# Performance work log

Measured on AMD Instinct MI355X. Metric: run time of the kernel, lower is better.

## Reference

```python
"""Hybrid decoder layer with parallel head groups (Hymba-style integration).

Layer (repeated DEPTH times, separate parameters per layer):
  h = h + 1/2 * SwiGLU_1(RMSNorm(h))                         # macaron first half-step FFN
  h = h + W_out [ DiffAttn(RMSNorm(h)) || FoX(RMSNorm(h)) ]  # parallel head groups
  h = h + 1/2 * SwiGLU_2(RMSNorm(h))                         # macaron second half-step FFN
Final RMSNorm. 16 learned meta tokens are prepended before the first layer and
dropped from the output.

Inputs:  x (BATCH, SEQ, D_MODEL) float32, per-layer parameters stacked on a
         leading DEPTH axis, meta_tokens (N_META, D_MODEL).
Output:  (BATCH, SEQ, D_MODEL).
"""
import math
import jax, jax.numpy as jnp
from jax import lax
import numpy as np

D_MODEL = 1024
BATCH = 4
SEQ = 8192
DEPTH = 1

N_META = 16
BLOCK = 128
N_PAD = BLOCK - N_META
D_MIX = D_MODEL
DIFF_WIDTH = D_MIX // 2
DIFF_V_DIM = 128
DIFF_QK_DIM = DIFF_V_DIM // 2
DIFF_HEADS = DIFF_WIDTH // DIFF_V_DIM
FOX_WIDTH = D_MIX - DIFF_WIDTH
FOX_HEAD_DIM = 64
FOX_HEADS = FOX_WIDTH // FOX_HEAD_DIM
ROPE_DIMS = DIFF_QK_DIM // 4
ROPE_THETA = 500000.0
D_FF = ((8 * D_MODEL // 3 + 255) // 256) * 256
RMS_EPS = 1e-6
SUBLN_EPS = 1e-5
NEG_INF = -1e30
DIFF_Q_COLS = DIFF_HEADS * 2 * DIFF_QK_DIM
DIFF_K_COLS = DIFF_HEADS * 2 * DIFF_QK_DIM
DIFF_V_COLS = DIFF_HEADS * DIFF_V_DIM
FOX_Q_COLS = FOX_HEADS * FOX_HEAD_DIM
FOX_K_COLS = FOX_HEADS * FOX_HEAD_DIM
FOX_V_COLS = FOX_HEADS * FOX_HEAD_DIM
FOX_F_COLS = FOX_HEADS
IN_COLS = DIFF_Q_COLS + DIFF_K_COLS + DIFF_V_COLS + FOX_Q_COLS + FOX_K_COLS + FOX_V_COLS + FOX_F_COLS
SPLITS = list(np.cumsum([DIFF_Q_COLS, DIFF_K_COLS, DIFF_V_COLS, FOX_Q_COLS, FOX_K_COLS, FOX_V_COLS]))


def lambda_init_fn(layer_idx):
    return 0.8 - 0.6 * math.exp(-0.3 * layer_idx)


def rmsnorm(x, g, eps=RMS_EPS):
    xf = x.astype(jnp.float32)
    y = xf * lax.rsqrt(jnp.mean(xf * xf, axis=-1, keepdims=True) + eps)
    return (y * g.astype(jnp.float32)).astype(x.dtype)


def swiglu(x, w_gate_up, w_down):
    g, u = jnp.split(x @ w_gate_up, 2, axis=-1)
    return (jax.nn.silu(g) * u) @ w_down


def apply_partial_rope(t, cos, sin):
    tf = t.astype(jnp.float32)
    half = ROPE_DIMS // 2
    x1 = tf[..., :half]
    x2 = tf[..., half:ROPE_DIMS]
    rot = jnp.concatenate([x1 * cos - x2 * sin, x2 * cos + x1 * sin, tf[..., ROPE_DIMS:]], axis=-1)
    return rot.astype(t.dtype)


def hybrid_mixer(hn, w_in, b_forget, lam_q1, lam_k1, lam_q2, lam_k2, subln_g, w_out, lambda_init):
    B, L, _ = hn.shape
    Lp = L + N_PAD
    n_blocks = Lp // BLOCK
    proj = hn @ w_in
    dq, dk, dv, fq, fk, fv, fl = jnp.split(proj, SPLITS, axis=-1)
    pad = lambda t: jnp.pad(t, ((0, 0), (N_PAD, 0), (0, 0)))

    pos = (jnp.arange(Lp, dtype=jnp.int32) - N_PAD).astype(jnp.float32)
    inv_freq = jnp.power(ROPE_THETA, -jnp.arange(0, ROPE_DIMS, 2, dtype=jnp.float32) / ROPE_DIMS)
    ang = pos[:, None] * inv_freq[None, :]
    cos = jnp.cos(ang)[None, :, None, None, :]
    sin = jnp.sin(ang)[None, :, None, None, :]

    dq = apply_partial_rope(pad(dq).reshape(B, Lp, DIFF_HEADS, 2, DIFF_QK_DIM), cos, sin).transpose(0, 2, 3, 1, 4)
    dk = apply_partial_rope(pad(dk).reshape(B, Lp, DIFF_HEADS, 2, DIFF_QK_DIM), cos, sin).transpose(0, 2, 3, 1, 4)
    dv = pad(dv).reshape(B, Lp, DIFF_HEADS, DIFF_V_DIM).transpose(0, 2, 1, 3)
    lam = (jnp.exp(jnp.sum(lam_q1.astype(jnp.float32) * lam_k1.astype(jnp.float32)))
           - jnp.exp(jnp.sum(lam_q2.astype(jnp.float32) * lam_k2.astype(jnp.float32)))
           + lambda_init)

    fq = pad(fq).reshape(B, Lp, FOX_HEADS, FOX_HEAD_DIM).transpose(0, 2, 1, 3)
    fk = pad(fk).reshape(B, Lp, FOX_HEADS, FOX_HEAD_DIM).transpose(0, 2, 1, 3)
    fv = pad(fv).reshape(B, Lp, FOX_HEADS, FOX_HEAD_DIM).transpose(0, 2, 1, 3)
    log_f = jax.nn.log_sigmoid(fl.astype(jnp.float32) + b_forget.astype(jnp.float32))
    log_f = jnp.pad(log_f, ((0, 0), (N_PAD, 0), (0, 0)))
    cum = jnp.cumsum(log_f, axis=1).transpose(0, 2, 1)

    diff_scale = DIFF_QK_DIM ** -0.5
    fox_scale = FOX_HEAD_DIM ** -0.5
    kidx = jnp.arange(Lp, dtype=jnp.int32)

    def block(i):
        start = i * BLOCK
        qidx = start + jnp.arange(BLOCK, dtype=jnp.int32)
        valid = (kidx[None, :] <= qidx[:, None]) & (kidx[None, :] >= N_PAD)
        q_d = lax.dynamic_slice_in_dim(dq, start, BLOCK, axis=3)
        s_d = jnp.einsum('bhcqd,bhckd->bhcqk', q_d, dk, preferred_element_type=jnp.float32) * diff_scale
        p_d = jax.nn.softmax(jnp.where(valid, s_d, NEG_INF), axis=-1)
        a_d = p_d[:, :, 0] - lam * p_d[:, :, 1]
        o_d = jnp.einsum('bhqk,bhkd->bhqd', a_d.astype(dv.dtype), dv)
        o_d = rmsnorm(o_d, subln_g, SUBLN_EPS) * (1.0 - lambda_init)
        q_f = lax.dynamic_slice_in_dim(fq, start, BLOCK, axis=2)
        c_q = lax.dynamic_slice_in_dim(cum, start, BLOCK, axis=2)
        s_f = (jnp.einsum('bhqd,bhkd->bhqk', q_f, fk, preferred_element_type=jnp.float32) * fox_scale
               + c_q[..., :, None] - cum[..., None, :])
        p_f = jax.nn.softmax(jnp.where(valid, s_f, NEG_INF), axis=-1)
        o_f = jnp.einsum('bhqk,bhkd->bhqd', p_f.astype(fv.dtype), fv)
        return jnp.concatenate([
            o_d.transpose(0, 2, 1, 3).reshape(B, BLOCK, DIFF_WIDTH),
            o_f.transpose(0, 2, 1, 3).reshape(B, BLOCK, FOX_WIDTH)], axis=-1)

    outs = lax.map(block, jnp.arange(n_blocks, dtype=jnp.int32))
    o = outs.transpose(1, 0, 2, 3).reshape(B, Lp, D_MIX)[:, N_PAD:]
    return o @ w_out


def setup_inputs(seed: int = 0) -> dict:
    key = jax.random.key(seed)
    ks = jax.random.split(key, 20)
    f32 = jnp.float32
    nrm = lambda k, shape, scale: jax.random.normal(k, shape, f32) * scale
    gain = lambda k, shape: 1.0 + 0.02 * jax.random.normal(k, shape, f32)
    return {
        "x": jax.random.normal(ks[0], (BATCH, SEQ, D_MODEL), f32),
        "meta_tokens": nrm(ks[1], (N_META, D_MODEL), 1.0),
        "ffn1_norm_g": gain(ks[2], (DEPTH, D_MODEL)),
        "ffn1_w_gate_up": nrm(ks[3], (DEPTH, D_MODEL, 2 * D_FF), D_MODEL ** -0.5),
        "ffn1_w_down": nrm(ks[4], (DEPTH, D_FF, D_MODEL), D_FF ** -0.5),
        "mix_norm_g": gain(ks[5], (DEPTH, D_MODEL)),
        "w_in": nrm(ks[6], (DEPTH, D_MODEL, IN_COLS), D_MODEL ** -0.5),
        "b_forget": 1.0 + 0.1 * jax.random.normal(ks[7], (DEPTH, FOX_HEADS), f32),
        "lam_q1": nrm(ks[8], (DEPTH, DIFF_QK_DIM), 0.1),
        "lam_k1": nrm(ks[9], (DEPTH, DIFF_QK_DIM), 0.1),
        "lam_q2": nrm(ks[10], (DEPTH, DIFF_QK_DIM), 0.1),
        "lam_k2": nrm(ks[11], (DEPTH, DIFF_QK_DIM), 0.1),
        "diff_subln_g": gain(ks[12], (DEPTH, DIFF_V_DIM)),
        "w_out": nrm(ks[13], (DEPTH, D_MIX, D_MODEL), D_MIX ** -0.5),
        "ffn2_norm_g": gain(ks[14], (DEPTH, D_MODEL)),
        "ffn2_w_gate_up": nrm(ks[15], (DEPTH, D_MODEL, 2 * D_FF), D_MODEL ** -0.5),
        "ffn2_w_down": nrm(ks[16], (DEPTH, D_FF, D_MODEL), D_FF ** -0.5),
        "final_norm_g": gain(ks[17], (D_MODEL,)),
    }


def reference(x, meta_tokens, ffn1_norm_g, ffn1_w_gate_up, ffn1_w_down, mix_norm_g, w_in, b_forget,
              lam_q1, lam_k1, lam_q2, lam_k2, diff_subln_g, w_out, ffn2_norm_g, ffn2_w_gate_up,
              ffn2_w_down, final_norm_g):
    B = x.shape[0]
    meta = jnp.broadcast_to(meta_tokens.astype(x.dtype)[None], (B, N_META, D_MODEL))
    h = jnp.concatenate([meta, x], axis=1)
    for layer in range(DEPTH):
        h = h + 0.5 * swiglu(rmsnorm(h, ffn1_norm_g[layer]), ffn1_w_gate_up[layer], ffn1_w_down[layer])
        h = h + hybrid_mixer(rmsnorm(h, mix_norm_g[layer]), w_in[layer], b_forget[layer],
                             lam_q1[layer], lam_k1[layer], lam_q2[layer], lam_k2[layer],
                             diff_subln_g[layer], w_out[layer], lambda_init_fn(layer))
        h = h + 0.5 * swiglu(rmsnorm(h, ffn2_norm_g[layer]), ffn2_w_gate_up[layer], ffn2_w_down[layer])
    return rmsnorm(h, final_norm_g)[:, N_META:]
```

## Files before the change

kernel.hip:

```cpp
#include <hip/hip_runtime.h>
#include <hip/hip_cooperative_groups.h>
namespace cg = cooperative_groups;
#include <cstdio>
#include <cstdint>

typedef unsigned short bf16_t;
typedef unsigned u32x4 __attribute__((ext_vector_type(4)));
typedef float f32x4 __attribute__((ext_vector_type(4)));
#define LAS __attribute__((address_space(3)))

constexpr int D = 1024, BATCH = 4, SEQ = 8192, NMETA = 16, NPAD = 240, REAL0 = 256, LP = 8448, TP = BATCH * LP;
constexpr int DFF = 2816, NGU = 2 * DFF, NIN = 3080, NINP = 3328;
constexpr int QKW = 2048;
constexpr float RMS_EPS = 1e-6f, SUBLN_EPS = 1e-5f, LAMBDA_INIT = 0.2f;
constexpr float QSCALE = 0.18033688011112042f;
constexpr float LOG2E = 1.4426950408889634f;
constexpr float NEGBIG = -1e30f;

constexpr size_t MiB = 1u << 20;
constexpr size_t WS_CTL = 0;
constexpr size_t WS_AT0 = 64 * 1024, WS_ACTT = 128 * 1024, WS_H1T = 320 * 1024, WS_SSQM = 384 * 1024;
constexpr size_t WS_SSQ = 1 * MiB;
constexpr size_t WS_LOGF = 4 * MiB;
constexpr size_t WS_CUM = 6 * MiB;
// ... 73 lines not shown
        for (int j = 0; j < 4; ++j) { v[j] = src ? *((const f32x4*)src + lane + 64 * j) : (f32x4){0.f, 0.f, 0.f, 0.f}; u[j] = src2 ? *((const f32x4*)src2 + lane + 64 * j) : (f32x4){0.f, 0.f, 0.f, 0.f}; }
#pragma unroll
        for (int j = 0; j < 4; ++j) { s += (v[j].x * v[j].x + v[j].y * v[j].y) + (v[j].z * v[j].z + v[j].w * v[j].w); s2 += (u[j].x * u[j].x + u[j].y * u[j].y) + (u[j].z * u[j].z + u[j].w * u[j].w); }
        s = wave_sum(s); s2 = wave_sum(s2);
        unsigned long long* o8 = (unsigned long long*)(HB + (size_t)row * D) + lane;
#pragma unroll
        for (int j = 0; j < 4; ++j) o8[64 * j] = (unsigned long long)pk2(v[j].x, v[j].y) | ((unsigned long long)pk2(v[j].z, v[j].w) << 32);
        if (lane < 4) ssq[(size_t)lane * TP + row] = (lane == 0) ? s : 0.f;
        if (has2) {
            unsigned long long* p8 = (unsigned long long*)(HB + (size_t)row2 * D) + lane;
#pragma unroll
            for (int j = 0; j < 4; ++j) p8[64 * j] = (unsigned long long)pk2(u[j].x, u[j].y) | ((unsigned long long)pk2(u[j].z, u[j].w) << 32);
            if (lane < 4) ssq[(size_t)lane * TP + row2] = (lane == 0) ? s2 : 0.f;
        }
    }
    float* rope = (float*)(ws + WS_ROPE);
    for (int e = gw * 64 + lane; e < (NMETA + SEQ) * 8; e += NGW * 64) {
        const int pos = e >> 3, i = e & 7;
        const double invf = (i == 0) ? 1.0 : (i == 1) ? 0.19392274474868576 : (i == 2) ? 0.03760603093086393 : (i == 3) ? 0.007292664737217109 :
                            (i == 4) ? 0.001414213562373095 : (i == 5) ? 0.0002742481756762073 : (i == 6) ? 5.318295896944988e-05 : 1.031338537721246e-05;
        double rev = (double)pos * invf * 0.15915494309189535; rev -= floor(rev);
        const float rf = (float)rev;
        rope[2 * e] = __builtin_amdgcn_cosf(rf); rope[2 * e + 1] = __builtin_amdgcn_sinf(rf);
    }
    if (gw >= 8 && gw < 8 + NMETA) {
        const int r = gw - 8; const float* src = P.in[1] + (size_t)r * D; const float* g1 = P.in[2]; float* AT0 = (float*)(ws + WS_AT0);
        float v[16]; float sq = 0.f;
#pragma unroll
        for (int j = 0; j < 16; ++j) { v[j] = src[lane + 64 * j]; sq += v[j] * v[j]; }
        const float rs = rsqrtf(wave_sum(sq) * (1.0f / D) + RMS_EPS);
#pragma unroll
        for (int j = 0; j < 16; ++j) { const int k = lane + 64 * j; AT0[k * 16 + r] = v[j] * rs * g1[k]; }
        if (lane == 0) ((float*)(ws + WS_SSQM))[r] = 0.f;
    }
    if (gw == 0) {
        const float a = wave_sum(P.in[8][lane] * P.in[9][lane]), b = wave_sum(P.in[10][lane] * P.in[11][lane]);
        if (lane == 0) { ((float*)(ws + WS_CTL))[0] = expf(a) - expf(b) + LAMBDA_INIT; ((unsigned*)(ws + WS_CTL))[16] = 0u; }
        if (lane < 8) ((unsigned*)(ws + WS_CTL))[64 + 64 * lane] = 0u;
    }
}

__device__ __forceinline__ void zero_pad_kv(unsigned char* ws, int gw, int NGW, int lane) {
    {
        float* logf = (float*)(ws + WS_LOGF); bf16_t* QKz = (bf16_t*)(ws + WS_BIG); bf16_t* VTz = (bf16_t*)(ws + WS_VT);
        for (int e = gw * 64 + lane; e < BATCH * NPAD * 8; e += NGW * 64) { const int b = e / (NPAD * 8), o = e % (NPAD * 8); logf[(size_t)b * LP * 8 + o] = 0.f; }
        for (int e = gw * 64 + lane; e < BATCH * 48 * (QKW / 8); e += NGW * 64) { const int b = e / (48 * (QKW / 8)), o = e % (48 * (QKW / 8)); *(u32x4*)(QKz + ((size_t)b * LP + 192) * QKW + (size_t)o * 8) = (u32x4){0u, 0u, 0u, 0u}; }
        for (int e = gw * 64 + lane; e < BATCH * 1024 * 6; e += NGW * 64) { const int bv = e / 6, o = e % 6; *(u32x4*)(VTz + (size_t)bv * LP + 192 + o * 8) = (u32x4){0u, 0u, 0u, 0u}; }
    }
}

__device__ __forceinline__ float row_rstd(const float* ssq, int row) { return rsqrtf(ssq[row] * (1.0f / D) + RMS_EPS); }

struct EpiSwiglu {
    const float* ssq; bf16_t* ACT;
    __device__ __forceinline__ void operator()(int row, int col, const F8& v, const F8& w, float rstd) const {
        float a[8];
#pragma unroll
        for (int j = 0; j < 8; ++j) { const float g = v.v[j] * rstd, u = w.v[j] * rstd; a[j] = g * u * __builtin_amdgcn_rcpf(1.f + __builtin_amdgcn_exp2f(-LOG2E * g)); }
        u32x4 o; o.x = pk2(a[0], a[1]); o.y = pk2(a[2], a[3]); o.z = pk2(a[4], a[5]); o.w = pk2(a[6], a[7]);
        *(u32x4*)(ACT + (size_t)row * DFF + col) = o;
    }
};
struct EpiResid {
    const Params* P; int from_x; float scale; float* H; bf16_t* HB; const bf16_t* HBin;
    __device__ __forceinline__ F8 load(int row, int col) const {
        F8 r;
        if (from_x) { const float* src = h0_row(*P, row); f32x4 b0 = {0.f, 0.f, 0.f, 0.f}, b1 = b0; if (src) { b0 = *(const f32x4*)(src + col); b1 = *(const f32x4*)(src + col + 4); }
            r.v[0] = b0.x; r.v[1] = b0.y; r.v[2] = b0.z; r.v[3] = b0.w; r.v[4] = b1.x; r.v[5] = b1.y; r.v[6] = b1.z; r.v[7] = b1.w; }
        else { const u32x4 w = *(const u32x4*)(HBin + (size_t)row * D + col);
            r.v[0] = bflo(w.x); r.v[1] = bfhi(w.x); r.v[2] = bflo(w.y); r.v[3] = bfhi(w.y); r.v[4] = bflo(w.z); r.v[5] = bfhi(w.z); r.v[6] = bflo(w.w); r.v[7] = bfhi(w.w); }
        return r;
    }
    __device__ __forceinline__ float finish(int row, int col, const F8& v, const F8& bs) const {
        f32x4 h0 = {bs.v[0] + scale * v.v[0], bs.v[1] + scale * v.v[1], bs.v[2] + scale * v.v[2], bs.v[3] + scale * v.v[3]};
        f32x4 h1 = {bs.v[4] + scale * v.v[4], bs.v[5] + scale * v.v[5], bs.v[6] + scale * v.v[6], bs.v[7] + scale * v.v[7]};
        if (H) { *(f32x4*)(H + (size_t)row * D + col) = h0; *(f32x4*)(H + (size_t)row * D + col + 4) = h1; }
        if (HB) { u32x4 o; o.x = pk2(h0.x, h0.y); o.y = pk2(h0.z, h0.w); o.z = pk2(h1.x, h1.y); o.w = pk2(h1.z, h1.w); *(u32x4*)(HB + (size_t)row * D + col) = o; }
        return (h0.x * h0.x + h0.y * h0.y) + (h0.z * h0.z + h0.w * h0.w) + (h1.x * h1.x + h1.y * h1.y) + (h1.z * h1.z + h1.w * h1.w);
    }
    __device__ __forceinline__ float operator()(int row, int col, const F8& v) const { return finish(row, col, v, load(row, col)); }
};
struct EpiInproj {
    const float* rope; const float* bforget; bf16_t* QK; bf16_t* VT; float* logf;
    __device__ __forceinline__ void operator()(int row, int col, const F8& v, const F8& w) const {
        const int b = row / LP, p = row % LP;
        if (col < 1024 || (col >= 1536 && col < 2560)) {
            float a[8]; int dst;
#pragma unroll
            for (int j = 0; j < 8; ++j) a[j] = v.v[j];
            if (col < 1024) {
                const int d = col & 63;
                if (d < 16 && p >= NPAD) {
                    const float* cs = rope + (size_t)(p - NPAD) * 16;
#pragma unroll
                    for (int j = 0; j < 8; ++j) { const float c = cs[2 * j], s = cs[2 * j + 1]; a[j] = (d < 8) ? v.v[j] * c - w.v[j] * s : v.v[j] * c + w.v[j] * s; }
                }
                if (col < 512) {
#pragma unroll
                    for (int j = 0; j < 8; ++j) a[j] *= QSCALE;
                }
                dst = col;
            } else {
                if (col < 2048) {
#pragma unroll
                    for (int j = 0; j < 8; ++j) a[j] *= QSCALE;
                }
                dst = col - 512;
            }
            u32x4 o; o.x = pk2(a[0], a[1]); o.y = pk2(a[2], a[3]); o.z = pk2(a[4], a[5]); o.w = pk2(a[6], a[7]);
            *(u32x4*)(QK + (size_t)row * QKW + dst) = o;
        } else if (col < 3072) {
            const int vcol = (col < 1536) ? col - 1024 : col - 2560 + 512;
            bf16_t* dstp = VT + ((size_t)b * 1024 + vcol) * LP + p;
#pragma unroll
            for (int j = 0; j < 8; ++j) dstp[(size_t)j * LP] = (bf16_t)f2bf(v.v[j]);
        } else if (col == 3072) {
            f32x4 o0, o1; float r[8];
#pragma unroll
            for (int j = 0; j < 8; ++j) { const float x = v.v[j] + bforget[j]; r[j] = (p >= NPAD) ? (fminf(x, 0.f) - log1pf(__expf(-fabsf(x)))) : 0.f; }
            o0 = (f32x4){r[0], r[1], r[2], r[3]}; o1 = (f32x4){r[4], r[5], r[6], r[7]};
            *(f32x4*)(logf + (size_t)row * 8) = o0; *(f32x4*)(logf + (size_t)row * 8 + 4) = o1;
        }
    }
};

template <int MODE  >
__global__ void __launch_bounds__(256) naive_gemm(Params P, const bf16_t* A, const bf16_t* Bt, int K, int norm_in, int norm_out, int from_x, float scale, int writeHB) {
    const int row = blockIdx.x * 256 + threadIdx.x;
    const int c16 = blockIdx.y * 16;
    int n0;
    if (MODE == 0) { const int pn = c16 >> 7, c = c16 & 127; n0 = pn * 256 + c; } else n0 = c16;
    constexpr int NACC = (MODE == 0) ? 32 : 16;
    float acc[NACC];
#pragma unroll
    for (int i = 0; i < NACC; ++i) acc[i] = 0.f;
    const bf16_t* ap = A + (size_t)row * K;
    for (int k = 0; k < K; k += 8) {
        const u32x4 av = *(const u32x4*)(ap + k);
        float a[8] = {bflo(av.x), bfhi(av.x), bflo(av.y), bfhi(av.y), bflo(av.z), bfhi(av.z), bflo(av.w), bfhi(av.w)};
#pragma unroll
        for (int i = 0; i < NACC; ++i) {
            const int n = n0 + (i & 15) + ((i >> 4) << 7);
            const u32x4 bv = *(const u32x4*)(Bt + (size_t)n * K + k);
            acc[i] += a[0] * bflo(bv.x) + a[1] * bfhi(bv.x) + a[2] * bflo(bv.y) + a[3] * bfhi(bv.y) + a[4] * bflo(bv.z) + a[5] * bfhi(bv.z) + a[6] * bflo(bv.w) + a[7] * bfhi(bv.w);
        }
    }
    float* ssq = (float*)(P.ws + WS_SSQ);
    if (MODE == 0) {
        const float rstd = row_rstd(ssq + (size_t)norm_in * TP, row);
        EpiSwiglu E{nullptr, (bf16_t*)(P.ws + WS_BIG)};
        F8 g0, g1, u0, u1;
#pragma unroll
        for (int j = 0; j < 8; ++j) { g0.v[j] = acc[j]; g1.v[j] = acc[8 + j]; u0.v[j] = acc[16 + j]; u1.v[j] = acc[24 + j]; }
        E(row, c16, g0, u0, rstd); E(row, c16 + 8, g1, u1, rstd);
    } else if (MODE == 1) {
        EpiResid E{&P, from_x, scale, (float*)(P.ws + WS_H), writeHB ? (bf16_t*)P.out : nullptr};
        F8 v0, v1;
#pragma unroll
        for (int j = 0; j < 8; ++j) { v0.v[j] = acc[j]; v1.v[j] = acc[8 + j]; }
        const float s = E(row, c16, v0) + E(row, c16 + 8, v1);
        atomicAdd(ssq + (size_t)norm_out * TP + row, s);
    } else {
        const float rstd = row_rstd(ssq + (size_t)norm_in * TP, row);
        EpiInproj E{(const float*)(P.ws + WS_ROPE), P.in[7], (bf16_t*)(P.ws + WS_BIG), (bf16_t*)(P.ws + WS_VT), (float*)(P.ws + WS_LOGF)};
        F8 v0, v1;
#pragma unroll
// ... 356 lines not shown
}


__device__ __forceinline__ void gates_rows(const Params& P, int widx, int nw, int lane) {
    typedef short bf16x8 __attribute__((ext_vector_type(8))); typedef float f32x16 __attribute__((ext_vector_type(16)));
    const bf16_t* HB = (const bf16_t*)P.out; const bf16_t* WG = (const bf16_t*)(P.ws + WS_WIN) + (size_t)3072 * D;
    const float* ssq1 = (const float*)(P.ws + WS_SSQ) + TP; float* logf = (float*)(P.ws + WS_LOGF); const float* bfg = P.in[7];
    const int ql = lane & 31, hi = lane >> 5;
    for (int t = widx; t < 1024; t += nw) {
        const int lt = t >> 3, row0 = (lt + (lt >> 5) + 1) * 256 + (t & 7) * 32;
        const bf16_t* ap = WG + (size_t)ql * D + 8 * hi; const bf16_t* bp = HB + (size_t)(row0 + ql) * D + 8 * hi;
        f32x16 acc;
#pragma unroll
        for (int r = 0; r < 16; ++r) acc[r] = 0.f;
#pragma unroll 16
        for (int ks = 0; ks < 64; ++ks) { const bf16x8 a = *(const bf16x8*)(ap + 16 * ks), b = *(const bf16x8*)(bp + 16 * ks); acc = __builtin_amdgcn_mfma_f32_32x32x16_bf16(a, b, acc, 0, 0, 0); }
        const int row = row0 + ql; const float rstd = row_rstd(ssq1, row);
        f32x4 o;
#pragma unroll
        for (int j = 0; j < 4; ++j) { const float x = acc[j] * rstd + bfg[4 * hi + j]; o[j] = fminf(x, 0.f) - log1pf(__expf(-fabsf(x))); }
        *(f32x4*)(logf + (size_t)row * 8 + 4 * hi) = o;
    }
}

struct LiveOrder {
    pg8::StaticOrder S;
    __device__ void init(int N, int G, int c) { S.init(128 * 256, N, G, c); }
    __device__ bool next(int i, pg8::Unit& u) const { if (!S.next(i, u)) return false; u.pm = u.pm + (u.pm >> 5) + 1; return true; }
    __device__ __forceinline__ void a_ready(const pg8::Unit&) const {}
    __device__ __forceinline__ void done(const pg8::Unit&) const {}
};
__device__ __forceinline__ F8 acc8(const f32x4 (&acc)[2][2][4][2], int ai, int bj, int m) {
    F8 r; const f32x4 a = acc[ai][bj][m][0], b = acc[ai][bj][m][1];
    r.v[0] = a[0]; r.v[1] = a[1]; r.v[2] = a[2]; r.v[3] = a[3]; r.v[4] = b[0]; r.v[5] = b[1]; r.v[6] = b[2]; r.v[7] = b[3]; return r;
}
struct PgSwiglu {
    static constexpr bool PERM = true, AFTER_DRAIN = false;
    const float* ssq_in; bf16_t* ACT;
    __device__ __forceinline__ void operator()(const f32x4 (&acc)[2][2][4][2], const pg8::Unit& u, int wr, int wc, int fr, int fq) const {
        const EpiSwiglu E{nullptr, ACT};
        const int col = u.pn * 128 + wc * 32 + 8 * fq;
        float rs[2][4];
#pragma unroll
        for (int ai = 0; ai < 2; ++ai)
#pragma unroll
            for (int m = 0; m < 4; ++m) rs[ai][m] = ssq_in[u.pm * 256 + ai * 128 + wr * 64 + m * 16 + fr];
#pragma unroll
        for (int ai = 0; ai < 2; ++ai)
#pragma unroll
            for (int m = 0; m < 4; ++m) rs[ai][m] = rsqrtf(rs[ai][m] * (1.0f / D) + RMS_EPS);
#pragma unroll
        for (int ai = 0; ai < 2; ++ai)
#pragma unroll
            for (int m = 0; m < 4; ++m) { const int row = u.pm * 256 + ai * 128 + wr * 64 + m * 16 + fr;
                E(row, col, acc8(acc, ai, 0, m), acc8(acc, ai, 1, m), rs[ai][m]); }
    }
};
struct PgResid {
    static constexpr bool PERM = true, AFTER_DRAIN = false;
    EpiResid E; float* ssq_out;
    __device__ __forceinline__ void operator()(const f32x4 (&acc)[2][2][4][2], const pg8::Unit& u, int wr, int wc, int fr, int fq) const {
#pragma unroll
        for (int ai = 0; ai < 2; ++ai) {
            F8 bs[4][2];
#pragma unroll
            for (int m = 0; m < 4; ++m)
#pragma unroll
                for (int bj = 0; bj < 2; ++bj) bs[m][bj] = E.load(u.pm * 256 + ai * 128 + wr * 64 + m * 16 + fr, u.pn * 256 + bj * 128 + wc * 32 + 8 * fq);
#pragma unroll
            for (int m = 0; m < 4; ++m) { const int row = u.pm * 256 + ai * 128 + wr * 64 + m * 16 + fr; float s = 0.f;
#pragma unroll
                for (int bj = 0; bj < 2; ++bj) s += E.finish(row, u.pn * 256 + bj * 128 + wc * 32 + 8 * fq, acc8(acc, ai, bj, m), bs[m][bj]);
                s += __shfl_xor(s, 16); s += __shfl_xor(s, 32);
                if (fq == 0) unsafeAtomicAdd(ssq_out + row, s); }
        }
    }
};
struct PgInproj {
    static constexpr bool PERM = true, AFTER_DRAIN = false;
    EpiInproj E; const float* ssq_in;
    __device__ __forceinline__ void operator()(const f32x4 (&acc)[2][2][4][2], const pg8::Unit& u, int wr, int wc, int fr, int fq) const {
        const bool rope_tile = u.pn < 4;
        float rs[2][4];
#pragma unroll
        for (int ai = 0; ai < 2; ++ai)
#pragma unroll
            for (int m = 0; m < 4; ++m) rs[ai][m] = ssq_in[u.pm * 256 + ai * 128 + wr * 64 + m * 16 + fr];
#pragma unroll
        for (int ai = 0; ai < 2; ++ai)
#pragma unroll
            for (int m = 0; m < 4; ++m) rs[ai][m] = rsqrtf(rs[ai][m] * (1.0f / D) + RMS_EPS);
#pragma unroll
        for (int ai = 0; ai < 2; ++ai)
#pragma unroll
            for (int m = 0; m < 4; ++m) { const int row = u.pm * 256 + ai * 128 + wr * 64 + m * 16 + fr; const float rstd = rs[ai][m];
#pragma unroll
                for (int bj = 0; bj < 2; ++bj) { F8 v = acc8(acc, ai, bj, m), w;
#pragma unroll
                    for (int j = 0; j < 8; ++j) v.v[j] *= rstd;
                    if (rope_tile) {
#pragma unroll
                        for (int j = 0; j < 8; ++j) w.v[j] = __shfl_xor(v.v[j], 16);
                    } else w = v;
                    E(row, u.pn * 256 + bj * 128 + wc * 32 + 8 * fq, v, w); } }
    }
};


namespace fa {
typedef short bf16x8 __attribute__((ext_vector_type(8)));
typedef float f32x16 __attribute__((ext_vector_type(16)));
typedef unsigned u32x2 __attribute__((ext_vector_type(2)));
typedef float f32x2_t __attribute__((ext_vector_type(2))); typedef __bf16 bf16x2_t __attribute__((ext_vector_type(2)));
__device__ __forceinline__ unsigned cvtpk(float lo, float hi) { f32x2_t v = {lo, hi}; bf16x2_t b = __builtin_convertvector(v, bf16x2_t); return __builtin_bit_cast(unsigned, b); }
constexpr int KS = 272, VS = 272;
constexpr int OFF_K = 0, OFF_V = 128 * KS, OFF_CK = OFF_V + 128 * VS, BUF = OFF_CK + 1024;
constexpr int OFF_X = 0, OFF_UNIT = 2 * BUF;
constexpr int NUNITS = 64 * 32, KT0 = 3;
static_assert(65536 <= BUF && OFF_UNIT + 64 <= 147456, "fa LDS map");
#define FA_MFMA(a, b, c) __builtin_amdgcn_mfma_f32_32x32x16_bf16((a), (b), (c), 0, 0, 0)
__device__ __forceinline__ float max3f(float a, float b, float c) { return __builtin_fmaxf(__builtin_fmaxf(a, b), c); }

template <bool DIFF>
__device__ __forceinline__ void unit(const Params& P, LAS unsigned char* L, int b, int hu, int qb, float lam) {
    constexpr int NDB = DIFF ? 4 : 2;
    const int tid = threadIdx.x, lane = tid & 63, w = __builtin_amdgcn_readfirstlane(tid >> 6), g = w >> 2, wq = w & 3, ql = lane & 31, hi = lane >> 5;
    const bf16_t* QK = (const bf16_t*)(P.ws + WS_BIG); const bf16_t* VT = (const bf16_t*)(P.ws + WS_VT); const float* cum = (const float*)(P.ws + WS_CUM);
    bf16_t* AO = (bf16_t*)(P.ws + WS_AO);
    const int qbw = DIFF ? qb : 2 * qb + g;
    const int st_top = DIFF ? qb : 2 * qb + 1;
    const int qcol = DIFF ? hu * 128 + g * 64 : 1024 + hu * 64;
    const int kcol0 = DIFF ? 512 + hu * 128 : 1536 + hu * 64;
    const int vcol0 = DIFF ? hu * 128 : 512 + hu * 64;
    const int q_abs = 128 * qbw + 32 * wq + ql;
    const size_t qrow = (size_t)b * LP + q_abs;
    bf16x8 qf[4];
#pragma unroll
    for (int ds = 0; ds < 4; ++ds) qf[ds] = *(const bf16x8*)(QK + qrow * QKW + qcol + 16 * ds + 8 * hi);
    const float cq = DIFF ? 0.f : cum[((size_t)b * 8 + hu) * LP + q_abs];
    const bf16_t* kg = DIFF ? QK + ((size_t)b * LP + (tid >> 4)) * QKW + kcol0 + 8 * (tid & 15) : QK + ((size_t)b * LP + (tid >> 3)) * QKW + kcol0 + 8 * (tid & 7);
    const int kl = DIFF ? (tid >> 4) * KS + 16 * (tid & 15) : (tid >> 3) * KS + 16 * (tid & 7);
    const bf16_t* vg = VT + ((size_t)b * 1024 + vcol0 + (tid >> 4)) * LP + 8 * (tid & 15);
    const int vl = (tid >> 4) * VS + 16 * (tid & 15);
    const float* cgp = cum + ((size_t)b * 8 + hu) * LP + (tid & 127);
    u32x4 rk0, rk1, rk2, rk3, rv0, rv1, rv2, rv3; float rc = 0.f;
#define FA_LOAD(st) do { const bf16_t* kp_ = kg + (size_t)(128 * (st)) * QKW; const bf16_t* vp_ = vg + 128 * (st); \
        if (DIFF) { rk0 = *(const u32x4*)(kp_); rk1 = *(const u32x4*)(kp_ + (size_t)32 * QKW); rk2 = *(const u32x4*)(kp_ + (size_t)64 * QKW); rk3 = *(const u32x4*)(kp_ + (size_t)96 * QKW); \
            rv0 = *(const u32x4*)(vp_); rv1 = *(const u32x4*)(vp_ + (size_t)32 * LP); rv2 = *(const u32x4*)(vp_ + (size_t)64 * LP); rv3 = *(const u32x4*)(vp_ + (size_t)96 * LP); } \
        else { rk0 = *(const u32x4*)(kp_); rk1 = *(const u32x4*)(kp_ + (size_t)64 * QKW); rv0 = *(const u32x4*)(vp_); rv1 = *(const u32x4*)(vp_ + (size_t)32 * LP); if (tid < 128) rc = cgp[128 * (st)]; } } while (0)
#define FA_STORE(bo) do { LAS unsigned char* kd_ = L + (bo) + OFF_K + kl; LAS unsigned char* vd_ = L + (bo) + OFF_V + vl; \
        if (DIFF) { *(LAS u32x4*)(kd_) = rk0; *(LAS u32x4*)(kd_ + 32 * KS) = rk1; *(LAS u32x4*)(kd_ + 64 * KS) = rk2; *(LAS u32x4*)(kd_ + 96 * KS) = rk3; \
            *(LAS u32x4*)(vd_) = rv0; *(LAS u32x4*)(vd_ + 32 * VS) = rv1; *(LAS u32x4*)(vd_ + 64 * VS) = rv2; *(LAS u32x4*)(vd_ + 96 * VS) = rv3; } \
        else { *(LAS u32x4*)(kd_) = rk0; *(LAS u32x4*)(kd_ + 64 * KS) = rk1; *(LAS u32x4*)(vd_) = rv0; *(LAS u32x4*)(vd_ + 32 * VS) = rv1; if (tid < 128) *(LAS float*)(L + (bo) + OFF_CK + 4 * tid) = rc; } } while (0)
    const int pim = (ql & 0x13) | ((ql & 4) << 1) | ((ql & 8) >> 1);
    const int ka = pim * KS + ((DIFF ? 64 * g : 0) + 8 * hi) * 2;
    const int va = ql * VS + 16 * hi;
    float m_ref = 0.f, l = 0.f;
    bool first = true;
    f32x16 oacc[NDB];
#pragma unroll
    for (int db = 0; db < NDB; ++db)
#pragma unroll
        for (int r = 0; r < 16; ++r) oacc[db][r] = 0.f;
    f32x16 negm, lacc;
#pragma unroll
    for (int r = 0; r < 16; ++r) { negm[r] = 0.f; lacc[r] = 0.f; }
// ... 74 lines not shown
#pragma unroll
                    for (int db = 0; db < NDB; ++db)
#pragma unroll
                        for (int r = 0; r < 16; ++r) oacc[db][r] *= f; }
#pragma unroll
                for (int r = 0; r < 16; ++r) { s0[r] -= dl; s1[r] -= dl; }
                if (DIFF) {
#pragma unroll
                    for (int r = 0; r < 16; ++r) negm[r] = -m_ref;
                }
                first = false;
            }
            if (!__all(tmpost < -150.0f)) {
            float ps = 0.f, ps2 = 0.f;
#pragma unroll
            for (int r = 0; r < 16; ++r) { s0[r] = __builtin_amdgcn_exp2f(s0[r]); s1[r] = __builtin_amdgcn_exp2f(s1[r]); if (DIFF) { ps += s0[r]; ps2 += s1[r]; asm volatile("" : "+v"(ps), "+v"(ps2)); } }
            if (DIFF) l += ps + ps2;
            bf16x8 pb[4];
            { u32x4 t0 = {cvtpk(s0[0], s0[1]), cvtpk(s0[2], s0[3]), cvtpk(s0[4], s0[5]), cvtpk(s0[6], s0[7])}; pb[0] = __builtin_bit_cast(bf16x8, t0);
              u32x4 t1 = {cvtpk(s0[8], s0[9]), cvtpk(s0[10], s0[11]), cvtpk(s0[12], s0[13]), cvtpk(s0[14], s0[15])}; pb[1] = __builtin_bit_cast(bf16x8, t1);
              u32x4 t2 = {cvtpk(s1[0], s1[1]), cvtpk(s1[2], s1[3]), cvtpk(s1[4], s1[5]), cvtpk(s1[6], s1[7])}; pb[2] = __builtin_bit_cast(bf16x8, t2);
              u32x4 t3 = {cvtpk(s1[8], s1[9]), cvtpk(s1[10], s1[11]), cvtpk(s1[12], s1[13]), cvtpk(s1[14], s1[15])}; pb[3] = __builtin_bit_cast(bf16x8, t3); }
            __builtin_amdgcn_s_setprio(1);
#pragma unroll
            for (int ks = 0; ks < 4; ++ks) {
#pragma unroll
                for (int db = 0; db < NDB; ++db) { const bf16x8 av = *(const LAS bf16x8*)(Vb + va + 32 * db * VS + 32 * ks); oacc[db] = FA_MFMA(av, pb[ks], oacc[db]); }
                if (!DIFF) lacc = FA_MFMA(onesf, pb[ks], lacc);
            }
            __builtin_amdgcn_s_setprio(0);
            }
        }
        }
        if (st - 1 > st_end) FA_STORE(bo ^ BUF);
        __syncthreads();
        bo ^= BUF;
    }
#undef FA_LOAD
#undef FA_STORE
    if (DIFF) l += __shfl_xor(l, 32); else l = __shfl(lacc[0], ql);
    const float inv = (q_abs >= NPAD) ? 1.0f / l : 0.f;
    if (DIFF) {
        LAS float* X = (LAS float*)(L + OFF_X);
        if (g == 1) {
#pragma unroll
            for (int db = 0; db < NDB; ++db)
#pragma unroll
                for (int r = 0; r < 16; ++r) X[((wq * 4 + db) * 16 + r) * 64 + lane] = oacc[db][r] * inv;
        }
        __syncthreads();
        if (g == 0) {
            float ss = 0.f;
#pragma unroll
            for (int db = 0; db < NDB; ++db)
#pragma unroll
                for (int r = 0; r < 16; ++r) { const float c = oacc[db][r] * inv - lam * X[((wq * 4 + db) * 16 + r) * 64 + lane]; oacc[db][r] = c; ss += c * c; }
            ss += __shfl_xor(ss, 32);
            const float rr = rsqrtf(ss * (1.0f / 128.f) + SUBLN_EPS);
            bf16_t* dst = AO + qrow * D + hu * 128;
#pragma unroll
            for (int db = 0; db < NDB; ++db)
#pragma unroll
                for (int t = 0; t < 4; ++t) { const int d = 32 * db + 8 * t + 4 * hi;
                    u32x2 o; o.x = cvtpk(oacc[db][4 * t] * rr, oacc[db][4 * t + 1] * rr); o.y = cvtpk(oacc[db][4 * t + 2] * rr, oacc[db][4 * t + 3] * rr);
                    *(u32x2*)(dst + d) = o; }
        }
    } else {
        bf16_t* dst = AO + qrow * D + 512 + hu * 64;
#pragma unroll
        for (int db = 0; db < NDB; ++db)
#pragma unroll
            for (int t = 0; t < 4; ++t) { const int d = 32 * db + 8 * t + 4 * hi;
                u32x2 o; o.x = cvtpk(oacc[db][4 * t] * inv, oacc[db][4 * t + 1] * inv); o.y = cvtpk(oacc[db][4 * t + 2] * inv, oacc[db][4 * t + 3] * inv);
                *(u32x2*)(dst + d) = o; }
    }
}

__device__ __forceinline__ void phase(const Params& P, LAS unsigned char* L) {
    const int tid = threadIdx.x;
    unsigned* ctr = (unsigned*)(P.ws + WS_CTL) + 64;
    LAS int* su = (LAS int*)(L + OFF_UNIT);
    const float lam = ((const float*)(P.ws + WS_CTL))[0];
    const int x0 = (int)(__builtin_amdgcn_s_getreg((3 << 11) | 20) & 7u);
    int a = 0, x = x0;
    int nxt = 0;
    if (tid == 0) nxt = (int)atomicAdd(ctr + 64 * x, 1u);
    for (;;) {
        if (tid == 0) *su = nxt;
        __syncthreads();
        const int i = __builtin_amdgcn_readfirstlane(*su);
        __syncthreads();
        if (i >= 256) { if (++a == 8) break; x = (x0 + a) & 7; if (tid == 0) nxt = (int)atomicAdd(ctr + 64 * x, 1u); continue; }
        if (tid == 0) nxt = (int)atomicAdd(ctr + 64 * x, 1u);
        if (i < 128) { const int d = 2 * x + (i & 1); unit<true>(P, L, d >> 2, d & 3, 65 - (i >> 1), lam); }
        else { const int j = i - 128; const int f = 4 * x + (j & 3); unit<false>(P, L, f >> 3, f & 7, 32 - (j >> 2), lam); }
    }
}
}

#ifndef FAST_ATTN
#define FAST_ATTN 1
#endif
template <bool DIFF> __global__ void __launch_bounds__(256) naive_attn(Params P) { naive_attn_body<DIFF>(P, threadIdx.x, blockIdx.x, blockIdx.y, blockIdx.z); }
#define XB_TMO      128
#define XB_XCNT(j)  (256  + 64 * (j))
#define XB_XSUB(j)  (1280 + 64 * (j))
#define XB_XGEN(j)  (2304 + 64 * (j))
#define XB_TOP      3328
#define XB_TOPGEN   3392
#define XCD_BAR_WORDS 3456
#define XB_SPIN_CAP (1u << 18)

__device__ __forceinline__ unsigned xb_ld(unsigned* p)              { return __hip_atomic_load(p, __ATOMIC_RELAXED, __HIP_MEMORY_SCOPE_AGENT); }
__device__ __forceinline__ unsigned xb_add(unsigned* p, unsigned v) { return __hip_atomic_fetch_add(p, v, __ATOMIC_RELAXED, __HIP_MEMORY_SCOPE_AGENT); }
__device__ __forceinline__ unsigned xb_xcc_id() { return (unsigned)__builtin_amdgcn_s_getreg((3 << 11) | 20) & 0xFu; }
#define XB_SPIN(cond, bar) do { unsigned _sp = 0; while (cond) { __builtin_amdgcn_s_sleep(1); \
    if ((++_sp & 255u) == 0u) { if (xb_ld(&(bar)[XB_TMO])) break; if (_sp > XB_SPIN_CAP) { atomicAdd(&(bar)[XB_TMO], 1u); break; } } } } while (0)

struct XcdBarrier {
    unsigned* bar; unsigned x;
    volatile LAS unsigned* st;
};

__device__ __forceinline__ XcdBarrier xcd_barrier_post(unsigned* bar, volatile LAS unsigned* st) {
    XcdBarrier b; b.bar = bar; b.x = xb_xcc_id(); b.st = st;
    if (threadIdx.x == 0) (void)xb_add(&bar[XB_XCNT(b.x)], 1u);
    return b;
}
__device__ __forceinline__ void xcd_barrier_complete(unsigned* bar, unsigned x, unsigned& nloc, unsigned& nx) {
    const unsigned G = gridDim.x * gridDim.y * gridDim.z;
    unsigned sum, cnt, mine, sp = 0u;
    for (;;) {
        sum = 0u; cnt = 0u; mine = 0u;
#pragma unroll
        for (unsigned j = 0; j < 16; ++j) { const unsigned c = xb_ld(&bar[XB_XCNT(j)]); sum += c; cnt += (c > 0u) ? 1u : 0u; mine = (j == x) ? c : mine; }
        if (sum == G) break;
        __builtin_amdgcn_s_sleep(1);
        if ((++sp & 255u) == 0u) { if (xb_ld(&bar[XB_TMO])) break; if (sp > XB_SPIN_CAP) { atomicAdd(&bar[XB_TMO], 1u); break; } }
    }
    nloc = mine > 0u ? mine : 1u; nx = cnt > 0u ? cnt : 1u;
}

__device__ __forceinline__ void xcd_barrier(const XcdBarrier& b) {
    asm volatile("s_waitcnt vmcnt(0)" ::: "memory");
    __syncthreads();
    if (threadIdx.x == 0) {
        unsigned* bar = b.bar;
        __builtin_amdgcn_s_waitcnt(0);
        unsigned nloc = b.st[0], nx = b.st[1];
        if (nloc == 0u) { xcd_barrier_complete(bar, b.x, nloc, nx); b.st[0] = nloc; b.st[1] = nx; }
        const unsigned old = xb_add(&bar[XB_XSUB(b.x)], 1u);
        const unsigned gen = old / nloc;
        if (old + 1u == (gen + 1u) * nloc) {
            __builtin_amdgcn_fence(__ATOMIC_RELEASE, "agent");
            asm volatile("s_waitcnt vmcnt(0)" ::: "memory");
            const unsigned og = xb_add(&bar[XB_TOP], 1u);
            const unsigned tg = og / nx;
            if (og + 1u == (tg + 1u) * nx) xb_add(&bar[XB_TOPGEN], 1u);
            else XB_SPIN(xb_ld(&bar[XB_TOPGEN]) == tg, bar);
            __builtin_amdgcn_fence(__ATOMIC_ACQUIRE, "agent");
            xb_add(&bar[XB_XGEN(b.x)], 1u);
            asm volatile("s_waitcnt vmcnt(0)" ::: "memory");
        } else {
            XB_SPIN(xb_ld(&bar[XB_XGEN(b.x)]) == gen, bar);
            __builtin_amdgcn_fence(__ATOMIC_ACQUIRE, "agent");
            asm volatile("s_waitcnt vmcnt(0)" ::: "memory");
        }
    }
    __syncthreads();
}

constexpr size_t WS_XBAR = 16 * 1024;
constexpr int LDS_XBST = 147456 - 64;
constexpr int LDS_BYTES = 147456;
constexpr int N_PHASES = 10;
#ifndef MK_PER_PHASE
// ... 111 lines not shown
```

Measured before the change: 2.025 ms.

## Specialize rope tiles in in-proj epilogue and drop atomic prefetch in attention scheduler

Adds a dedicated epilogue path for the Q/K rope tiles of the in-projection GEMM. It preloads the rope cos/sin values as vector loads per row group, then applies the RMS scale, rope and Q scaling before writing bf16 directly, skipping the general per-column branching. Separately, the attention work-stealing loop no longer prefetches the next unit index with an atomic before doing the current unit. It fetches synchronously each iteration instead, which simplifies the control flow but puts the atomic latency on the critical path.

```diff
diff --git a/kernel.hip b/kernel.hip
--- a/kernel.hip
+++ b/kernel.hip
@@ -179,6 +179,21 @@
 };
 struct EpiInproj {
     const float* rope; const float* bforget; bf16_t* QK; bf16_t* VT; float* logf;
+    __device__ __forceinline__ void qk_rope(int row, int col, const F8& v, const F8& w, const f32x4 (&cs4)[4]) const {
+        const int d = col & 63; float a[8];
+#pragma unroll
+        for (int j = 0; j < 8; ++j) a[j] = v.v[j];
+        if (d < 16) {
+#pragma unroll
+            for (int j = 0; j < 8; ++j) { const float c = cs4[j >> 1][2 * (j & 1)], sn = cs4[j >> 1][2 * (j & 1) + 1]; a[j] = (d < 8) ? v.v[j] * c - w.v[j] * sn : v.v[j] * c + w.v[j] * sn; }
+        }
+        if (col < 512) {
+#pragma unroll
+            for (int j = 0; j < 8; ++j) a[j] *= QSCALE;
+        }
+        u32x4 o; o.x = pk2(a[0], a[1]); o.y = pk2(a[2], a[3]); o.z = pk2(a[4], a[5]); o.w = pk2(a[6], a[7]);
+        *(u32x4*)(QK + (size_t)row * QKW + col) = o;
+    }
     __device__ __forceinline__ void operator()(int row, int col, const F8& v, const F8& w) const {
         const int b = row / LP, p = row % LP;
         if (col < 1024 || (col >= 1536 && col < 2560)) {
@@ -701,6 +716,33 @@
     __device__ __forceinline__ void operator()(const f32x4 (&acc)[2][2][4][2], const pg8::Unit& u, int wr, int wc, int fr, int fq) const {
         const bool rope_tile = u.pn < 4;
         float rs[2][4];
+        if (rope_tile) {
+            const bool need = ((wc & 1) == 0) && (fq < 2);
+            float rr[2][4];
+#pragma unroll
+            for (int ai = 0; ai < 2; ++ai)
+#pragma unroll
+                for (int m = 0; m < 4; ++m) rr[ai][m] = ssq_in[u.pm * 256 + ai * 128 + wr * 64 + m * 16 + fr];
+#pragma unroll
+            for (int ah = 0; ah < 4; ++ah) {
+                const int ai = ah >> 1, m0 = (ah & 1) * 2;
+                f32x4 cst[2][4];
+#pragma unroll
+                for (int mm = 0; mm < 2; ++mm) { const int p = (u.pm * 256 + ai * 128 + wr * 64 + (m0 + mm) * 16 + fr) % LP; const f32x4* cp = (const f32x4*)(E.rope + (size_t)(need ? p - NPAD : 0) * 16);
+#pragma unroll
+                    for (int i = 0; i < 4; ++i) cst[mm][i] = need ? cp[i] : (f32x4){0.f, 0.f, 0.f, 0.f}; }
+#pragma unroll
+                for (int mm = 0; mm < 2; ++mm) { const int m = m0 + mm; const int row = u.pm * 256 + ai * 128 + wr * 64 + m * 16 + fr; const float rstd = rsqrtf(rr[ai][m] * (1.0f / D) + RMS_EPS);
+#pragma unroll
+                    for (int bj = 0; bj < 2; ++bj) { F8 v = acc8(acc, ai, bj, m), w;
+#pragma unroll
+                        for (int j = 0; j < 8; ++j) v.v[j] *= rstd;
+#pragma unroll
+                        for (int j = 0; j < 8; ++j) w.v[j] = __shfl_xor(v.v[j], 16);
+                        E.qk_rope(row, u.pn * 256 + bj * 128 + wc * 32 + 8 * fq, v, w, cst[mm]); } }
+            }
+            return;
+        }
 #pragma unroll
         for (int ai = 0; ai < 2; ++ai)
 #pragma unroll
@@ -941,16 +983,14 @@
     LAS int* su = (LAS int*)(L + OFF_UNIT);
     const float lam = ((const float*)(P.ws + WS_CTL))[0];
     const int x0 = (int)(__builtin_amdgcn_s_getreg((3 << 11) | 20) & 7u);
-    int a = 0, x = x0;
-    int nxt = 0;
-    if (tid == 0) nxt = (int)atomicAdd(ctr + 64 * x, 1u);
+    int a = 0;
     for (;;) {
-        if (tid == 0) *su = nxt;
+        const int x = (x0 + a) & 7;
+        if (tid == 0) *su = (int)atomicAdd(ctr + 64 * x, 1u);
         __syncthreads();
         const int i = __builtin_amdgcn_readfirstlane(*su);
         __syncthreads();
-        if (i >= 256) { if (++a == 8) break; x = (x0 + a) & 7; if (tid == 0) nxt = (int)atomicAdd(ctr + 64 * x, 1u); continue; }
-        if (tid == 0) nxt = (int)atomicAdd(ctr + 64 * x, 1u);
+        if (i >= 256) { if (++a == 8) break; continue; }
         if (i < 128) { const int d = 2 * x + (i & 1); unit<true>(P, L, d >> 2, d & 3, 65 - (i >> 1), lam); }
         else { const int j = i - 128; const int f = 4 * x + (j & 3); unit<false>(P, L, f >> 3, f & 7, 32 - (j >> 2), lam); }
     }
```

Result: no change. 2.011 ms (-0.7%).
